# Kernel optimization log

Hardware: AMD Instinct MI355X
Metric: run time of the kernel (lower is better)

The kernel has to match this reference:

```python
import math
import jax, jax.numpy as jnp
from jax import lax
import numpy as np

D_MODEL = 1024
BATCH = 8
SEQ = 2048
DEPTH = 2

HEAD_DIM = 64
A_HEADS = 4
A_KV_HEADS = 2
B_HEADS = 6
C_HEADS = 6
D_MIX = (A_HEADS + B_HEADS + C_HEADS) * HEAD_DIM
D_FF = 2816
GRID_W = 64
ROPE_THETA = 10000.0
Q_BLOCK = 128
DIL_PAIRS = ((128, 1), (512, 4), (2048, 16))
REL_BUCKETS = 32
REL_MAX_DIST = 1024
CONV_K = 5
CHUNK = 64
NORM_EPS = 1e-6
NEG_INF = -1e30

A_QW = A_HEADS * HEAD_DIM
A_KVW = A_KV_HEADS * HEAD_DIM
B_W = B_HEADS * HEAD_DIM
C_W = C_HEADS * HEAD_DIM
IN_SIZES = (A_QW, A_KVW, A_KVW, B_W, B_W, B_W, C_W, C_W, C_W, C_W, 2 * C_HEADS, 2 * C_HEADS)
N_IN = sum(IN_SIZES)
IN_SPLITS = [int(s) for s in np.cumsum(IN_SIZES)[:-1]]


F32 = jnp.float32


def rms_norm(x, g):
    xf = x.astype(F32)
    y = xf * lax.rsqrt(jnp.mean(xf * xf, axis=-1, keepdims=True) + NORM_EPS)
    return (y * g.astype(F32)).astype(x.dtype)


def l2norm(x):
    return x * lax.rsqrt(jnp.sum(x * x, axis=-1, keepdims=True) + NORM_EPS)


def swiglu(x, wg, wu, wd):
    return (jax.nn.silu(x @ wg) * (x @ wu)) @ wd


def axial_rope(seq):
    rows = seq // GRID_W
    row = jnp.repeat(jnp.arange(rows), GRID_W).astype(F32)
    col = jnp.tile(jnp.arange(GRID_W), rows).astype(F32)
    n_freq = HEAD_DIM // 4
    inv = ROPE_THETA ** (-jnp.arange(n_freq, dtype=F32) / n_freq)
    ang = jnp.concatenate([row[:, None] * inv, col[:, None] * inv], axis=-1)
    return jnp.cos(ang), jnp.sin(ang)


def apply_rope(x, cos, sin):
    xf = x.astype(F32)
    half = HEAD_DIM // 2
    x1, x2 = xf[..., :half], xf[..., half:]
    c, s = cos[None, :, None, :], sin[None, :, None, :]
    return jnp.concatenate([x1 * c - x2 * s, x1 * s + x2 * c], axis=-1).astype(x.dtype)


def dense_gqa(q, k, v):
    B, S, Hq, D = q.shape
    Hkv = k.shape[2]
    G = Hq // Hkv
    nb = S // Q_BLOCK
    qb = q.reshape(B, nb, Q_BLOCK, Hkv, G, D).transpose(1, 0, 2, 3, 4, 5)

    def block(qi):
        s = jnp.einsum('bqhgd,bkhd->bhgqk', qi, k).astype(F32) * (D ** -0.5)
        p = jax.nn.softmax(s, axis=-1)
        return jnp.einsum('bhgqk,bkhd->bqhgd', p.astype(v.dtype), v)

    o = lax.map(block, qb)
    return o.transpose(1, 0, 2, 3, 4, 5).reshape(B, S, Hq * D)


def t5_bucket(rel):
    half = REL_BUCKETS // 2
    exact = half // 2
    sign = jnp.where(rel > 0, half, 0)
    n = jnp.abs(rel)
    nf = jnp.maximum(n, 1).astype(F32)
    large = exact + (jnp.log(nf / exact) / math.log(REL_MAX_DIST / exact) * (half - exact)).astype(jnp.int32)
    large = jnp.minimum(large, half - 1)
    return sign + jnp.where(n < exact, n, large)


def dilated_branch(q, k, v, rel_bias, window, dil):
    B, S, H, D = q.shape
    side = window // (2 * dil)
    blk = side
    L = S // dil
    nb = -(-L // blk)
    Lp = nb * blk

    def to_sub(x):
        x = x.reshape(B, L, dil, H, D).transpose(0, 2, 1, 3, 4)
        return jnp.pad(x, ((0, 0), (0, 0), (0, Lp - L), (0, 0), (0, 0)))

    def windows(x):
        xb = to_sub(x).reshape(B, dil, nb, blk, H, D)
        xb = jnp.pad(xb, ((0, 0), (0, 0), (1, 1), (0, 0), (0, 0), (0, 0)))
        return jnp.concatenate([xb[:, :, :-2], xb[:, :, 1:-1], xb[:, :, 2:]], axis=3)

    qs = to_sub(q).reshape(B, dil, nb, blk, H, D)
    kw, vw = windows(k), windows(v)
    s = jnp.einsum('brnqhd,brnkhd->brnhqk', qs, kw).astype(F32) * (D ** -0.5)
    qi = jnp.arange(blk)
    kj = jnp.arange(3 * blk)
    delta = kj[None, :] - blk - qi[:, None]
    key_sub = jnp.arange(nb)[:, None] * blk - blk + kj[None, :]
    mask = (jnp.abs(delta) <= side)[None] & ((key_sub >= 0) & (key_sub < L))[:, None, :]
    bias = rel_bias[t5_bucket(delta * dil)].astype(F32).transpose(2, 0, 1)
    s = jnp.where(mask[:, None], s + bias, NEG_INF)
    lse = jax.nn.logsumexp(s, axis=-1)
    p = jnp.exp(s - lse[..., None])
    o = jnp.einsum('brnhqk,brnkhd->brnqhd', p.astype(v.dtype), vw)
    o = o.reshape(B, dil, Lp, H, D)[:, :, :L].transpose(0, 2, 1, 3, 4).reshape(B, S, H, D)
    lse = lse.transpose(0, 1, 2, 4, 3).reshape(B, dil, Lp, H)[:, :, :L].transpose(0, 2, 1, 3).reshape(B, S, H)
    return o, lse


def dilated_mixture(q, k, v, rel_bias):
    outs, lses = [], []
    for window, dil in DIL_PAIRS:
        o, l = dilated_branch(q, k, v, rel_bias, window, dil)
        outs.append(o)
        lses.append(l)
    wts = jax.nn.softmax(jnp.stack(lses, axis=-1), axis=-1)
    o = jnp.einsum('bshgd,bshg->bshd', jnp.stack(outs, axis=3), wts.astype(outs[0].dtype))
    B, S, H, D = q.shape
    return o.reshape(B, S, H * D)


def short_conv(x, w):
    K, C = w.shape
    return lax.conv_general_dilated(x, w[:, None, :].astype(x.dtype), window_strides=(1,),
                                    padding=[(K // 2, K // 2)],
                                    dimension_numbers=('NWC', 'WIO', 'NWC'),
                                    feature_group_count=C)


def gated_delta_chunked(q, k, v, g, beta):
    B, H, S, Dk = q.shape
    Dv = v.shape[-1]
    N = S // CHUNK
    qc = q.reshape(B, H, N, CHUNK, Dk)
    kc = k.reshape(B, H, N, CHUNK, Dk)
    vc = v.reshape(B, H, N, CHUNK, Dv)
    gc = jnp.cumsum(g.reshape(B, H, N, CHUNK), axis=-1)
    bc = beta.reshape(B, H, N, CHUNK)
    tril = jnp.tril(jnp.ones((CHUNK, CHUNK), dtype=bool))
    strict = jnp.tril(jnp.ones((CHUNK, CHUNK), dtype=bool), -1)
    diff = gc[..., :, None] - gc[..., None, :]
    decay = jnp.where(tril, jnp.exp(jnp.where(tril, diff, 0.0)), 0.0)
    kb = kc * bc[..., None]
    vb = vc * bc[..., None]
    M = jnp.where(strict, jnp.einsum('bhnid,bhnjd->bhnij', kb, kc) * decay, 0.0)
    eye = jnp.eye(CHUNK, dtype=F32)
    T = lax.linalg.triangular_solve(eye + M, jnp.broadcast_to(eye, M.shape), left_side=True,
                                    lower=True, unit_diagonal=True)
    u = jnp.einsum('bhnij,bhnjv->bhniv', T, vb)
    w = jnp.einsum('bhnij,bhnjk->bhnik', T, kb * jnp.exp(gc)[..., None])
    a_intra = jnp.einsum('bhnid,bhnjd->bhnij', qc, kc) * decay

    def step(state, xs):
        q_i, k_i, u_i, w_i, g_i, a_i = xs
        v_new = u_i - jnp.einsum('bhck,bhkv->bhcv', w_i, state)
        o = (jnp.einsum('bhck,bhkv->bhcv', q_i * jnp.exp(g_i)[..., None], state)
             + jnp.einsum('bhij,bhjv->bhiv', a_i, v_new))
        g_last = g_i[..., -1:]
        state = (state * jnp.exp(g_last)[..., None]
                 + jnp.einsum('bhck,bhcv->bhkv', k_i * jnp.exp(g_last - g_i)[..., None], v_new))
        return state, o

    xs = tuple(jnp.moveaxis(t, 2, 0) for t in (qc, kc, u, w, gc, a_intra))
    state0 = jnp.zeros((B, H, Dk, Dv), F32)
    _, o = lax.scan(step, state0, xs)
    return jnp.moveaxis(o, 0, 2).reshape(B, H, S, Dv)


def gated_deltanet_bidir(cq, ck, cv, cz, cb, ca, conv_w, A_log, dt_bias, out_gain):
    B, S, _ = cq.shape
    qkv = jax.nn.silu(short_conv(jnp.concatenate([cq, ck, cv], axis=-1), conv_w)).astype(F32)
    q, k, v = jnp.split(qkv, 3, axis=-1)

    def heads(t):
        return t.reshape(B, S, C_HEADS, HEAD_DIM).transpose(0, 2, 1, 3)

    q = l2norm(heads(q)) * (HEAD_DIM ** -0.5)
    k = l2norm(heads(k))
    v = heads(v)
    beta = jax.nn.sigmoid(cb.astype(F32)).reshape(B, S, 2, C_HEADS).transpose(2, 0, 3, 1)
    g = (-jnp.exp(A_log.astype(F32))
         * jax.nn.softplus(ca.astype(F32).reshape(B, S, 2, C_HEADS) + dt_bias.astype(F32)))
    g = g.transpose(2, 0, 3, 1)
    flip = lambda t: jnp.flip(t, axis=2)
    qq = jnp.concatenate([q, flip(q)], axis=0)
    kk = jnp.concatenate([k, flip(k)], axis=0)
    vv = jnp.concatenate([v, flip(v)], axis=0)
    gg = jnp.concatenate([g[0], flip(g[1])], axis=0)
    bb = jnp.concatenate([beta[0], flip(beta[1])], axis=0)
    o = gated_delta_chunked(qq, kk, vv, gg, bb)
    o = o[:B] + flip(o[B:])
    o = rms_norm(o, out_gain) * jax.nn.silu(heads(cz.astype(F32)))
    return o.transpose(0, 2, 1, 3).reshape(B, S, C_W).astype(cq.dtype)


def hybrid_mixer(h, rel_bias, w_in, a_qn, a_kn, b_qn, b_kn, c_conv, c_A_log, c_dt_bias, c_out_norm, w_out):
    B, S, _ = h.shape
    proj = h @ w_in
    aq, ak, av, bq, bk, bv, cq, ck, cv, cz, cb, ca = jnp.split(proj, IN_SPLITS, axis=-1)
    cos, sin = axial_rope(S)
    aq = apply_rope(rms_norm(aq.reshape(B, S, A_HEADS, HEAD_DIM), a_qn), cos, sin)
    ak = apply_rope(rms_norm(ak.reshape(B, S, A_KV_HEADS, HEAD_DIM), a_kn), cos, sin)
    av = av.reshape(B, S, A_KV_HEADS, HEAD_DIM)
    out_a = dense_gqa(aq, ak, av)
    bq = rms_norm(bq.reshape(B, S, B_HEADS, HEAD_DIM), b_qn)
    bk = rms_norm(bk.reshape(B, S, B_HEADS, HEAD_DIM), b_kn)
    bv = bv.reshape(B, S, B_HEADS, HEAD_DIM)
    out_b = dilated_mixture(bq, bk, bv, rel_bias).astype(h.dtype)
    out_c = gated_deltanet_bidir(cq, ck, cv, cz, cb, ca, c_conv, c_A_log, c_dt_bias, c_out_norm)
    return jnp.concatenate([out_a, out_b, out_c], axis=-1) @ w_out


def setup_inputs(seed: int = 0) -> dict:
    key = jax.random.key(seed)
    ks = iter(jax.random.split(key, 40))
    L = DEPTH

    def nrm(shape, scale):
        return jax.random.normal(next(ks), shape, F32) * scale

    def gain(shape):
        return 1.0 + 0.02 * jax.random.normal(next(ks), shape, F32)

    x = nrm((BATCH, SEQ, D_MODEL), 1.0)
    rel_bias = nrm((REL_BUCKETS, B_HEADS), 0.5)
    ffn1_norm = gain((L, D_MODEL))
    ffn1_w_gate = nrm((L, D_MODEL, D_FF), D_MODEL ** -0.5)
    ffn1_w_up = nrm((L, D_MODEL, D_FF), D_MODEL ** -0.5)
    ffn1_w_down = nrm((L, D_FF, D_MODEL), D_FF ** -0.5)
    mix_norm = gain((L, D_MODEL))
    w_in = nrm((L, D_MODEL, N_IN), D_MODEL ** -0.5)
    a_q_norm = gain((L, HEAD_DIM))
    a_k_norm = gain((L, HEAD_DIM))
    b_q_norm = gain((L, HEAD_DIM))
    b_k_norm = gain((L, HEAD_DIM))
    c_conv = nrm((L, CONV_K, 3 * C_W), CONV_K ** -0.5)
    c_A_log = jnp.log(jax.random.uniform(next(ks), (L, 2, C_HEADS), F32, 1.0, 16.0))
    dt = jnp.exp(jax.random.uniform(next(ks), (L, 2, C_HEADS), F32, math.log(1e-3), math.log(1e-1)))
    c_dt_bias = dt + jnp.log(-jnp.expm1(-dt))
    c_out_norm = gain((L, HEAD_DIM))
    w_out = nrm((L, D_MIX, D_MODEL), D_MIX ** -0.5)
    ffn2_norm = gain((L, D_MODEL))
    ffn2_w_gate = nrm((L, D_MODEL, D_FF), D_MODEL ** -0.5)
    ffn2_w_up = nrm((L, D_MODEL, D_FF), D_MODEL ** -0.5)
    ffn2_w_down = nrm((L, D_FF, D_MODEL), D_FF ** -0.5)
    return {'x': x, 'rel_bias': rel_bias,
# ... rest of the reference not shown
```

## Files before the change

### kernel.hip

```cpp
#include <hip/hip_runtime.h>
#include <cstdio>
#include <cstdint>
#include <cstring>
constexpr int BATCH = 8, SEQ = 2048, DM = 1024, MT = BATCH * SEQ, DFF = 2816, NIN = 3224, NINP = 3328, NIN_MAIN = 3072, DEPTH = 2;
constexpr int NGU = 2 * DFF;
typedef unsigned short bf16;
typedef unsigned v4u __attribute__((ext_vector_type(4)));
typedef float f32x4 __attribute__((ext_vector_type(4)));
#define LAS __attribute__((address_space(3)))
#define GAS __attribute__((address_space(1)))

constexpr size_t MiB = 1u << 20;
constexpr size_t WS_CTL = 0, CTL_BYTES = 1 * MiB;
constexpr size_t WS_PB = 512 * 1024;
constexpr int PB_AQN = 0, PB_AKN = 64, PB_BQN = 128, PB_BKN = 192, PB_OUTG = 256, PB_ALOG = 320, PB_DTB = 332, PB_REFA = 344, PB_REFB = 345, PB_CONV = 384, PB_LAYER = 6144, PB_REL = 2 * PB_LAYER, PB_TB = PB_REL + 192, PB_FLOATS = PB_TB + 6 * 3 * 136;
constexpr size_t WS_SSQ = 1 * MiB;
constexpr size_t WS_W = 2 * MiB;
constexpr size_t W_GU = (size_t)NGU * DM * 2, W_D = (size_t)DM * DFF * 2, W_IN = (size_t)NINP * DM * 2, W_O = (size_t)DM * DM * 2;
constexpr size_t OFF_GU1 = 0, OFF_D1 = OFF_GU1 + W_GU, OFF_IN = OFF_D1 + W_D, OFF_O = OFF_IN + W_IN, OFF_GU2 = OFF_O + W_O, OFF_D2 = OFF_GU2 + W_GU, W_LAYER = OFF_D2 + W_D;
static_assert(W_LAYER * 2 == 83 * MiB, "weights");
constexpr size_t WS_HB = 85 * MiB;
constexpr size_t WS_R = 117 * MiB;
constexpr size_t WS_HID = WS_R;
constexpr size_t WS_QO = WS_R, WS_KA = WS_QO + 32 * MiB, WS_VA = WS_KA + 4 * MiB, WS_KB = WS_VA + 4 * MiB, WS_VB = WS_KB + 12 * MiB, WS_CR = WS_VB + 12 * MiB,
// ... 116 lines not shown
};

struct EpiResid {
    static constexpr bool PERM = false, AFTER_DRAIN = false; static constexpr int DUPN = (PROBE_EPI == 2) ? 1 : 0;
    const float* xin; float* fout; unsigned char* ws; float scale; int pad;
    __device__ __forceinline__ void operator()(const f32x4 (&acc)[2][2][4][2], const Unit& u, int wr, int wc, int fr, int fq, int ui, PG8_LAS unsigned char* lds) const {
        asm volatile("" : "+v"(fr), "+v"(fq));
        const int col0 = u.pn * BM + wc * 32 + 8 * fq; bf16_t* hb = (bf16_t*)(ws + WS_HB); float* ssq = (float*)(ws + WS_SSQ);
        const auto hbrs = __builtin_amdgcn_make_buffer_rsrc((void*)(ws + WS_HB), 0, MT * 1024 * 2, 0x00020000);
        const auto finish = [&](int ai, int m, const f32x4 (&h0)[2], const f32x4 (&h1)[2]) {
            const int row = u.pm * BM + ai * HALF + wr * 64 + m * 16 + fr;
            float ss = 0.f;
#pragma unroll
            for (int bj = 0; bj < 2; ++bj) {
                const size_t off = (size_t)row * 1024 + col0 + bj * HALF;
                const f32x4 o0 = h0[bj] + acc[ai][bj][m][0] * scale, o1 = h1[bj] + acc[ai][bj][m][1] * scale;
                if (fout) { *(f32x4*)(fout + off) = o0; *(f32x4*)(fout + off + 4) = o1; }
                else {
                    u32x4 w; w.x = cvt_pk_bf16(o0[0], o0[1]); w.y = cvt_pk_bf16(o0[2], o0[3]); w.z = cvt_pk_bf16(o1[0], o1[1]); w.w = cvt_pk_bf16(o1[2], o1[3]);
                    __builtin_amdgcn_raw_buffer_store_b128(w, hbrs, (unsigned)off * 2u, 0, 16);
                    ss += (o0[0] * o0[0] + o0[1] * o0[1]) + (o0[2] * o0[2] + o0[3] * o0[3]) + (o1[0] * o1[0] + o1[1] * o1[1]) + (o1[2] * o1[2] + o1[3] * o1[3]);
                }
            }
            if (!fout) { ss += __shfl_xor(ss, 16); ss += __shfl_xor(ss, 32); if (fq == 0) ssq[(size_t)row * 16 + u.pn * 4 + wc] = ss; }
        };
        if (xin) {
#pragma unroll
            for (int ai = 0; ai < 2; ++ai) {
                f32x4 pre[4][2][2];
#pragma unroll
                for (int m = 0; m < 4; ++m)
#pragma unroll
                    for (int bj = 0; bj < 2; ++bj) { const size_t off = (size_t)(u.pm * BM + ai * HALF + wr * 64 + m * 16 + fr) * 1024 + col0 + bj * HALF; pre[m][bj][0] = *(const f32x4*)(xin + off); pre[m][bj][1] = *(const f32x4*)(xin + off + 4); }
#pragma unroll
                for (int m = 0; m < 4; ++m) { const f32x4 h0[2] = {pre[m][0][0], pre[m][1][0]}, h1[2] = {pre[m][0][1], pre[m][1][1]}; finish(ai, m, h0, h1); }
                asm volatile("" ::: "memory");
            }
        } else {
            u32x4 praw[2][4][2];
#pragma unroll
            for (int ai = 0; ai < 2; ++ai)
#pragma unroll
                for (int m = 0; m < 4; ++m)
#pragma unroll
                    for (int bj = 0; bj < 2; ++bj) praw[ai][m][bj] = *(const u32x4*)(hb + (size_t)(u.pm * BM + ai * HALF + wr * 64 + m * 16 + fr) * 1024 + col0 + bj * HALF);
#pragma unroll
            for (int ai = 0; ai < 2; ++ai)
// ... 681 lines not shown
        for (int e = 0; e < 8; ++e) acc[e] = 0.f;
#pragma unroll
        for (int tp = 0; tp < 5; ++tp) { const u32x4 r = raw[k + tp];
#pragma unroll
            for (int e = 0; e < 4; ++e) { acc[2 * e] += __builtin_bit_cast(float, r[e] << 16) * w[tp][2 * e]; acc[2 * e + 1] += __builtin_bit_cast(float, r[e] & 0xffff0000u) * w[tp][2 * e + 1]; } }
        float ss = 0.f;
#pragma unroll
        for (int e = 0; e < 8; ++e) { acc[e] = acc[e] * __builtin_amdgcn_rcpf(1.0f + __expf(-acc[e])); ss += acc[e] * acc[e]; }
        float sc = 1.f;
        if (hs < 12) { ss += __shfl_xor(ss, 1); ss += __shfl_xor(ss, 2); ss += __shfl_xor(ss, 4); sc = __builtin_amdgcn_rsqf(ss + 1e-6f) * (hs < 6 ? 0.125f : 1.0f); }
        const u32x4 o = {cvtpk(acc[0] * sc, acc[1] * sc), cvtpk(acc[2] * sc, acc[3] * sc), cvtpk(acc[4] * sc, acc[5] * sc), cvtpk(acc[6] * sc, acc[7] * sc)};
        *(u32x4*)(dst + (rowb + t0 + k) * 384) = o;
    }
}

__device__ __forceinline__ void kk_tile(LAS unsigned char* lds, int p, int MF1, int tl, int lane);
constexpr int QS2 = 0, KS2 = 18432, AS2 = 36864, WS2 = 55296, US2 = 73728, UPB = 136, VS2 = US2 + 2 * 64 * UPB, MS1 = VS2 + 18432, TS1 = MS1 + 9216, TES1 = TS1 + 9216,
              GC2 = TES1 + 9216, BETA2 = GC2 + 512, EG2 = BETA2 + 512, EGL2 = EG2 + 512, LEND2 = EGL2 + 512;
static_assert(LEND2 <= 139264, "LDS (scan)");
__device__ __forceinline__ void kk_tile(LAS unsigned char* lds, int p, int MF1, int tl, int lane) {
    const int ti = tl >= 6 ? 3 : (tl >= 3 ? 2 : (tl >= 1 ? 1 : 0)), tj = tl - ti * (ti + 1) / 2, l15 = lane & 15, g = lane >> 4;
    const LAS unsigned char* ap = lds + KS2 + p * 9216 + (16 * ti + l15) * P + 16 * g; const LAS unsigned char* bp = lds + KS2 + p * 9216 + (16 * tj + l15) * P + 16 * g;
    f32x4v acc = (f32x4v){0.f, 0.f, 0.f, 0.f};
    acc = MFMA16(ld8(ap), ld8(bp), acc); acc = MFMA16(ld8(ap + 64), ld8(bp + 64), acc);
    const int j = 16 * tj + l15, i0 = 16 * ti + 4 * g;
    const float gcj = *(const LAS float*)(lds + GC2 + p * 256 + 4 * j), bj = *(const LAS float*)(lds + BETA2 + p * 256 + 4 * j);
    const f32x4v gci = *(const LAS f32x4v*)(lds + GC2 + p * 256 + 4 * i0);
#pragma unroll
    for (int e = 0; e < 4; ++e) { const int i = i0 + e;
        const float v = (i > j) ? acc[e] * __builtin_amdgcn_exp2f(gci[e] - gcj) * bj : 0.f;
        st_bf(lds + MS1 + i * P + 2 * j, v);
        if ((ti >> 1) == (tj >> 1)) *(LAS float*)(lds + MF1 + ((ti >> 1) * 1024 + (i & 31) * 32 + (j & 31)) * 4) = v; }
}
__device__ constexpr int sub_qoff(int r) { int s = 0; for (int q = 1; q < r; ++q) s += (q + 3) / 4; return s; }
__device__ __forceinline__ void scan_item(LAS unsigned char* lds, int item, int tid, unsigned char* ws, unsigned char* xs) {
    const int lane0 = tid & 63, wave = __builtin_amdgcn_readfirstlane(tid >> 6);
    int lane = lane0, r32 = lane & 31, hi = lane >> 5, g = lane >> 4, l15 = lane & 15;
#define CDN_IDS() do { lane = lane0; asm volatile("" : "+v"(lane)); r32 = lane & 31; hi = lane >> 5; g = lane >> 4; l15 = lane & 15; } while (0)
    const int dir = item & 1, bh = item >> 1, b = bh / 6, h = bh % 6;
    const size_t rowbase = (size_t)b * SEQ;
    const bf16* QN = (const bf16*)(xs + XS_QN) + h * 64; const bf16* KN = (const bf16*)(xs + XS_KN) + h * 64; const bf16* VC = (const bf16*)(ws + WS_VC) + h * 64;
    const float* GT = (const float*)(ws + WS_GT);
    bf16* OUT = dir ? ((bf16*)(ws + WS_QO) + 640 + h * 64) : ((bf16*)(ws + WS_CF) + h * 64); const int opitch = dir ? 1024 : 384;
    for (int i = tid; i < 36864 / 16; i += 512) *(LAS u32x4*)(lds + AS2 + i * 16) = (u32x4){0u, 0u, 0u, 0u};
    for (int i = tid; i < 27648 / 16; i += 512) *(LAS u32x4*)(lds + MS1 + i * 16) = (u32x4){0u, 0u, 0u, 0u};
    f32x4v St[4];
#pragma unroll
    for (int t = 0; t < 4; ++t) St[t] = (f32x4v){0.f, 0.f, 0.f, 0.f};
    const int prow = (tid >> 3) & 31, pc16 = tid & 7;
    u32x4 nq0 = {0u, 0u, 0u, 0u}, nq1 = nq0, nk0 = nq0, nk1 = nq0, nv0 = nq0, nv1 = nq0; float ng = 0.f, nb = 0.f;
#define CDN_PREFETCH(n) do { if (wave < 4) { const int c_ = dir ? 31 - (n) : (n); const size_t t0_ = rowbase + 64 * c_ + (dir ? 63 - prow : prow), t1_ = rowbase + 64 * c_ + (dir ? 31 - prow : 32 + prow); \
        nq0 = *(const u32x4*)(QN + t0_ * 384 + pc16 * 8); nk0 = *(const u32x4*)(KN + t0_ * 384 + pc16 * 8); nv0 = *(const u32x4*)(VC + t0_ * 384 + pc16 * 8); \
        nq1 = *(const u32x4*)(QN + t1_ * 384 + pc16 * 8); nk1 = *(const u32x4*)(KN + t1_ * 384 + pc16 * 8); nv1 = *(const u32x4*)(VC + t1_ * 384 + pc16 * 8); \
        if (wave == 3) { const size_t tg_ = rowbase + 64 * c_ + (dir ? 63 - lane0 : lane0); ng = GT[tg_ * 32 + 12 + dir * 6 + h]; nb = GT[tg_ * 32 + dir * 6 + h]; } } } while (0)
#define CDN_STAGE(pp) do { if (wave < 4) { \
        *(LAS u32x4*)(lds + QS2 + (pp) * 9216 + prow * P + pc16 * 16) = nq0; *(LAS u32x4*)(lds + QS2 + (pp) * 9216 + (32 + prow) * P + pc16 * 16) = nq1; \
        *(LAS u32x4*)(lds + KS2 + (pp) * 9216 + prow * P + pc16 * 16) = nk0; *(LAS u32x4*)(lds + KS2 + (pp) * 9216 + (32 + prow) * P + pc16 * 16) = nk1; \
        *(LAS u32x4*)(lds + VS2 + (pp) * 9216 + prow * P + pc16 * 16) = nv0; *(LAS u32x4*)(lds + VS2 + (pp) * 9216 + (32 + prow) * P + pc16 * 16) = nv1; \
        if (wave == 3) { float x = ng; \
            _Pragma("unroll") for (int off = 1; off < 64; off <<= 1) { const float y = __shfl_up(x, off); if (lane0 >= off) x += y; } \
            const float tot = __shfl(x, 63); const float x2 = x * 1.4426950408889634f, t2 = tot * 1.4426950408889634f; \
            *(LAS float*)(lds + GC2 + (pp) * 256 + 4 * lane0) = x2; *(LAS float*)(lds + BETA2 + (pp) * 256 + 4 * lane0) = nb; \
            *(LAS float*)(lds + EG2 + (pp) * 256 + 4 * lane0) = __builtin_amdgcn_exp2f(x2); *(LAS float*)(lds + EGL2 + (pp) * 256 + 4 * lane0) = __builtin_amdgcn_exp2f(t2 - x2); } } } while (0)
    CDN_PREFETCH(0);
    CDN_STAGE(0);
    CDN_PREFETCH(1);
    __syncthreads();
#pragma unroll 1
    for (int it = 0; it <= 32; ++it) {
        const int p = it & 1, q = p ^ 1;
        const int MF1 = US2 + p * 64 * UPB;
        CDN_IDS();
        bf16x8 vs0 = {0, 0, 0, 0, 0, 0, 0, 0}, vs1 = vs0, vb0 = vs0, vb1 = vs0, Sb0 = vs0, Sb1 = vs0;
        if (wave >= 4) {
            if (it < 32) { kk_tile(lds, p, MF1, wave - 4, lane); kk_tile(lds, p, MF1, wave, lane); }
        } else {
#pragma unroll 1
            for (int rp_ = 0; rp_ < (PROBE_STAGE == 6 ? 2 : 1); ++rp_)
            if (it >= 1) {
                const int e = 16 * wave + l15, n = it - 1;
                const LAS unsigned char* Qb = lds + QS2 + q * 9216; const LAS unsigned char* Kb = lds + KS2 + q * 9216; const LAS unsigned char* Ab = lds + AS2 + q * 9216;
                const LAS unsigned char* Wb = lds + WS2 + q * 9216; const LAS unsigned char* Ub = lds + US2 + q * 64 * UPB; const LAS unsigned char* EGb = lds + EG2 + q * 256; const LAS unsigned char* ELb = lds + EGL2 + q * 256;
                Sb0 = pack8(St[0][0], St[0][1], St[0][2], St[0][3], St[1][0], St[1][1], St[1][2], St[1][3]);
                Sb1 = pack8(St[2][0], St[2][1], St[2][2], St[2][3], St[3][0], St[3][1], St[3][2], St[3][3]);
                f32x4v vn[4];
#pragma unroll
                for (int t4 = 0; t4 < 4; ++t4) {
                    const LAS unsigned char* wp = Wb + (4 * g + (l15 >> 2)) * P + (16 * t4 + 4 * (l15 & 3)) * 2;
                    f32x4v acc = (f32x4v){0.f, 0.f, 0.f, 0.f};
                    acc = MFMA16(cat4(vtr(wp), vtr(wp + 16 * P)), Sb0, acc);
                    acc = MFMA16(cat4(vtr(wp + 32 * P), vtr(wp + 48 * P)), Sb1, acc);
                    const unsigned long long uu = *(const LAS unsigned long long*)(Ub + e * UPB + 2 * (16 * t4 + 4 * g));
                    const f32x4v u = {__builtin_bit_cast(float, (unsigned)uu << 16), __builtin_bit_cast(float, (unsigned)uu & 0xffff0000u), __builtin_bit_cast(float, (unsigned)(uu >> 32) << 16), __builtin_bit_cast(float, (unsigned)(uu >> 32) & 0xffff0000u)};
                    vn[t4] = u - acc;
                }
                vb0 = pack8(vn[0][0], vn[0][1], vn[0][2], vn[0][3], vn[1][0], vn[1][1], vn[1][2], vn[1][3]);
                vb1 = pack8(vn[2][0], vn[2][1], vn[2][2], vn[2][3], vn[3][0], vn[3][1], vn[3][2], vn[3][3]);
                f32x4v el[4];
#pragma unroll
                for (int t4 = 0; t4 < 4; ++t4) el[t4] = *(const LAS f32x4v*)(ELb + 4 * (16 * t4 + 4 * g));
                vs0 = pack8(vn[0][0] * el[0][0], vn[0][1] * el[0][1], vn[0][2] * el[0][2], vn[0][3] * el[0][3], vn[1][0] * el[1][0], vn[1][1] * el[1][1], vn[1][2] * el[1][2], vn[1][3] * el[1][3]);
                vs1 = pack8(vn[2][0] * el[2][0], vn[2][1] * el[2][1], vn[2][2] * el[2][2], vn[2][3] * el[2][3], vn[3][0] * el[3][0], vn[3][1] * el[3][1], vn[3][2] * el[3][2], vn[3][3] * el[3][3]);
            }
            if (it < 32 && wave == 3) { CDN_IDS(); kk_tile(lds, p, MF1, 8, lane); kk_tile(lds, p, MF1, 9, lane); }
        }
        __syncthreads();
        CDN_IDS();
        if (wave < 4 && it >= 1) {
            {   const int n = it - 1;
                const LAS unsigned char* Qb = lds + QS2 + q * 9216; const LAS unsigned char* Ab = lds + AS2 + q * 9216; const LAS unsigned char* EGb = lds + EG2 + q * 256;
                const int c = dir ? 31 - n : n;
#pragma unroll
                for (int t4 = 0; t4 < 4; ++t4) {
                    const LAS unsigned char* qp = Qb + (16 * t4 + l15) * P + 8 * g; const LAS unsigned char* ap = Ab + (4 * g + (l15 >> 2)) * P + (16 * t4 + 4 * (l15 & 3)) * 2;
                    f32x4v acc = (f32x4v){0.f, 0.f, 0.f, 0.f};
                    acc = MFMA16(Sb0, ld44(qp, qp + 32), acc);
                    acc = MFMA16(Sb1, ld44(qp + 64, qp + 96), acc);
                    const float egi = *(const LAS float*)(EGb + 4 * (16 * t4 + l15));
                    acc = acc * egi;
                    acc = MFMA16(vb0, cat4(vtr(ap), vtr(ap + 16 * P)), acc);
                    acc = MFMA16(vb1, cat4(vtr(ap + 32 * P), vtr(ap + 48 * P)), acc);
                    {   const int i = 16 * t4 + l15; const size_t tok = rowbase + 64 * c + (dir ? 63 - i : i);
                        *(unsigned long long*)(OUT + tok * opitch + 16 * wave + 4 * g) = (unsigned long long)cvtpk(acc[0], acc[1]) | ((unsigned long long)cvtpk(acc[2], acc[3]) << 32); }
                }
            }
            const LAS unsigned char* Kb = lds + KS2 + q * 9216; const float egL = *(const LAS float*)(lds + EG2 + q * 256 + 4 * 63);
#pragma unroll
            for (int t = 0; t < 4; ++t) {
                const LAS unsigned char* kp = Kb + (4 * g + (l15 >> 2)) * P + (16 * t + 4 * (l15 & 3)) * 2;
                f32x4v acc = St[t] * egL;
                acc = MFMA16(cat4(vtr(kp), vtr(kp + 16 * P)), vs0, acc);
                acc = MFMA16(cat4(vtr(kp + 32 * P), vtr(kp + 48 * P)), vs1, acc);
                St[t] = acc;
            }
        }
        if (it < 32 && (wave == 4 || wave == 5)) {
            const int B = wave - 4;
            if (lane < 32) {
                float x[16];
                const LAS float* mf = (const LAS float*)(lds + MF1) + B * 1024 + (g & 1) * (16 * 32 + 16);
                f32x4v mq[36];
#pragma unroll
                for (int r = 1; r < 16; ++r)
#pragma unroll
                    for (int k4 = 0; k4 * 4 < r; ++k4) mq[sub_qoff(r) + k4] = *(const LAS f32x4v*)(mf + r * 32 + 4 * k4);
                asm volatile("s_waitcnt lgkmcnt(0)" ::: "memory");
#define CDN_FNMA(a, mm, xx) asm("v_fma_f32 %0, -%1, %2, %0" : "+v"(a) : "v"(mm), "v"(xx))
#pragma unroll
                for (int r = 0; r < 16; ++r) {
                    float a0 = (r == l15) ? 1.f : 0.f, a1 = 0.f, a2 = 0.f, a3 = 0.f;
#pragma unroll
                    for (int k4 = 0; k4 * 4 < r; ++k4) { const f32x4v mr = mq[sub_qoff(r) + k4];
                        if (4 * k4 + 0 < r) CDN_FNMA(a0, mr[0], x[4 * k4 + 0]); if (4 * k4 + 1 < r) CDN_FNMA(a1, mr[1], x[4 * k4 + 1]); if (4 * k4 + 2 < r) CDN_FNMA(a2, mr[2], x[4 * k4 + 2]); if (4 * k4 + 3 < r) CDN_FNMA(a3, mr[3], x[4 * k4 + 3]); }
                    x[r] = (a0 + a1) + (a2 + a3);
                }
#undef CDN_FNMA
                const int jc0 = 32 * B + lane; const float eg0 = *(const LAS float*)(lds + EG2 + p * 256 + 4 * jc0);
#pragma unroll
                for (int r = 0; r < 16; ++r) { const int i = 32 * B + 16 * (g & 1) + r; st_bf2(lds + TS1 + i * P + 2 * jc0, lds + TES1 + i * P + 2 * jc0, x[r], x[r] * eg0); }
            }
            const bool valid = r32 < 16;
            f32x16 zero;
#pragma unroll
            for (int r = 0; r < 16; ++r) zero[r] = 0.f;
            bf16x8 af = ld8(lds + MS1 + (32 * B + 16 + l15) * P + (32 * B + 8 * hi) * 2);
            if (!valid) af = (bf16x8){0, 0, 0, 0, 0, 0, 0, 0};
            const LAS unsigned char* tp = lds + TS1 + (32 * B + 8 * hi + (l15 >> 2)) * P + (32 * B + 16 * ((lane >> 4) & 1) + 4 * (lane & 3)) * 2;
            const bf16x8 bf = cat4(vtr(tp), vtr(tp + 4 * P));
            const f32x16 X = MFMA32(af, bf, zero);
            const LAS unsigned char* t11 = lds + TS1 + (32 * B + 16 + l15) * P + (32 * B + 16 + 4 * hi) * 2;
            bf16x8 a2 = ld44(t11, t11 + 16);
            if (!valid) a2 = (bf16x8){0, 0, 0, 0, 0, 0, 0, 0};
            const f32x16 Y = MFMA32(a2, pack8(X[0], X[1], X[2], X[3], X[4], X[5], X[6], X[7]), zero);
            const int jc = 32 * B + r32; const float egj = *(const LAS float*)(lds + EG2 + p * 256 + 4 * (jc & 63));
            if (valid) {
#pragma unroll
                for (int r = 0; r < 8; ++r) { const int i = 32 * B + 16 + crow(r, hi); st_bf2(lds + TS1 + i * P + 2 * jc, lds + TES1 + i * P + 2 * jc, -Y[r], -Y[r] * egj); }
            }
        }
        __syncthreads();
        CDN_IDS();
        if (it < 32 && wave < 3) {
                const int I = wave > 0, J = wave > 1;
                f32x16 acc;
#pragma unroll
                for (int r = 0; r < 16; ++r) acc[r] = 0.f;
                const LAS unsigned char* ap = lds + QS2 + p * 9216 + (32 * I + r32) * P + 16 * hi; const LAS unsigned char* bp = lds + KS2 + p * 9216 + (32 * J + r32) * P + 16 * hi;
#pragma unroll
                for (int s = 0; s < 4; ++s) acc = MFMA32(ld8(ap + 32 * s), ld8(bp + 32 * s), acc);
                const int j = 32 * J + r32; const float gcj = *(const LAS float*)(lds + GC2 + p * 256 + 4 * j);
#pragma unroll
                for (int q4 = 0; q4 < 4; ++q4) {
                    const int i0 = 32 * I + 8 * q4 + 4 * hi; const f32x4v gci = *(const LAS f32x4v*)(lds + GC2 + p * 256 + 4 * i0);
                    float av[4];
#pragma unroll
                    for (int e = 0; e < 4; ++e) { const int i = i0 + e; av[e] = (i >= j) ? acc[4 * q4 + e] * __builtin_amdgcn_exp2f(gci[e] - gcj) : 0.f; }
                    *(LAS unsigned long long*)(lds + AS2 + p * 9216 + j * P + 2 * i0) = (unsigned long long)cvtpk(av[0], av[1]) | ((unsigned long long)cvtpk(av[2], av[3]) << 32);
                }
            }
        if (it + 1 < 32) { CDN_STAGE(q); if (it + 2 < 32) CDN_PREFETCH(it + 2); }
        if (it < 32 && wave >= 4) {
            const int ct = wave - 4; const int R = ct < 2 ? VS2 + p * 9216 : KS2 + p * 9216, coff = 32 * (ct & 1), TA = ct < 2 ? TS1 : TES1;
            const LAS unsigned char* rp = lds + R + (8 * hi + (l15 >> 2)) * P + (coff + 16 * ((lane >> 4) & 1) + 4 * (lane & 3)) * 2;
            f32x16 X0, Y, Z;
#pragma unroll
            for (int r = 0; r < 16; ++r) { X0[r] = 0.f; Y[r] = 0.f; Z[r] = 0.f; }
#pragma unroll
            for (int s = 0; s < 2; ++s) X0 = MFMA32(ld8(lds + TA + r32 * P + (16 * s + 8 * hi) * 2), cat4(vtr(rp + 16 * s * P), vtr(rp + (16 * s + 4) * P)), X0);
#pragma unroll
            for (int s = 0; s < 2; ++s) Z = MFMA32(ld8(lds + TA + (32 + r32) * P + (32 + 16 * s + 8 * hi) * 2), cat4(vtr(rp + (32 + 16 * s) * P), vtr(rp + (32 + 16 * s + 4) * P)), Z);
            { const LAS unsigned char* mp = lds + MS1 + (32 + r32) * P + 8 * hi;
              Y = MFMA32(ld44(mp, mp + 16), pack8(X0[0], X0[1], X0[2], X0[3], X0[4], X0[5], X0[6], X0[7]), Y);
              Y = MFMA32(ld44(mp + 32, mp + 48), pack8(X0[8], X0[9], X0[10], X0[11], X0[12], X0[13], X0[14], X0[15]), Y); }
            { const LAS unsigned char* t1 = lds + TS1 + (32 + r32) * P + 64 + 8 * hi;
              Z = MFMA32(ld44(t1, t1 + 16), pack8(-Y[0], -Y[1], -Y[2], -Y[3], -Y[4], -Y[5], -Y[6], -Y[7]), Z);
              Z = MFMA32(ld44(t1 + 32, t1 + 48), pack8(-Y[8], -Y[9], -Y[10], -Y[11], -Y[12], -Y[13], -Y[14], -Y[15]), Z); }
            const int col = coff + r32;
#pragma unroll
            for (int half = 0; half < 2; ++half)
#pragma unroll
                for (int q4 = 0; q4 < 4; ++q4) {
                    const int i0 = 32 * half + 8 * q4 + 4 * hi; const f32x4v bi = *(const LAS f32x4v*)(lds + BETA2 + p * 256 + 4 * i0);
// ... 117 lines not shown
        } else {
            XB_SPIN(xb_ld(&bar[XB_XGEN(b.x)]) == gen, bar);
            __builtin_amdgcn_fence(__ATOMIC_ACQUIRE, "agent");
            asm volatile("s_waitcnt vmcnt(0)" ::: "memory");
        }
    }
    __syncthreads();
}
constexpr int RING_BYTES = 139264, LDSCTL_OFF = RING_BYTES, MISC_OFF = LDSCTL_OFF + 320, LDS_BYTES = 147456;
constexpr int CW_TMO = 0, CW_BAR = 4096;
typedef GAS unsigned gu32;
#define RLX_AGENT __ATOMIC_RELAXED, __HIP_MEMORY_SCOPE_AGENT
#ifndef PROBE_MASK
#define PROBE_MASK 0
#endif
constexpr int popc9(int m) { int c = 0; for (int k = 0; k < 9; ++k) c += (m >> k) & 1; return c; }
constexpr int PH_PER_LAYER = 9 + popc9(PROBE_MASK), NPHASE = 1 + PH_PER_LAYER * DEPTH;
__device__ __forceinline__ int dup_at(int p) { int q = 0; for (int k = 0; k < 9; ++k) { const int n = 1 + ((PROBE_MASK >> k) & 1); if (p < q + n) return p - q; q += n; } return 0; }
#ifndef PROBE_SUB
#define PROBE_SUB 0
#endif
__device__ __forceinline__ int kind_at(int p) { int q = 0; for (int k = 0; k < 9; ++k) { const int n = 1 + ((PROBE_MASK >> k) & 1); if (p < q + n) return k; q += n; } return 8; }

__device__ __forceinline__ int mk_lane_id() { int l; asm volatile("v_mbcnt_lo_u32_b32 %0, -1, 0\n\tv_mbcnt_hi_u32_b32 %0, -1, %0" : "=v"(l)); return l; }
__global__ void __launch_bounds__(512, 2) mk_fwd(MKArgs a) {
    extern __shared__ __attribute__((aligned(16))) unsigned char lds_raw[];
    LAS unsigned char* lds = (LAS unsigned char*)lds_raw;
    volatile LAS unsigned* MISC = (volatile LAS unsigned*)(lds + MISC_OFF);
    const int tid0 = threadIdx.x;
    const int wave0 = __builtin_amdgcn_readfirstlane(tid0 >> 6);
    const int G = gridDim.x;
    unsigned char* ws = a.ws;
    for (int u = tid0; u < (LDS_BYTES - LDSCTL_OFF) / 4; u += 512) ((LAS unsigned*)(lds + LDSCTL_OFF))[u] = 0u;
    __syncthreads();
    const int lo = a.ph_lo, hi = a.ph_hi;
    XcdBarrier bar = xcd_barrier_post((unsigned*)(ws + WS_CTL) + CW_BAR + lo * 4096, MISC + 8);
#pragma unroll 1
    for (int ph = lo; ph < hi; ++ph) {
#define MK_TID() (wave0 * 64 + mk_lane_id())
        const int wave = wave0;
        int bid = blockIdx.x; asm volatile("" : "+s"(bid));
        const int l = ph == 0 ? 0 : (ph - 1) / PH_PER_LAYER, kind = ph == 0 ? -1 : kind_at((ph - 1) % PH_PER_LAYER);
        bf16* HB = (bf16*)(ws + WS_HB); bf16* HID = (bf16*)(ws + WS_HID);
        unsigned char* wl = ws + WS_W + (size_t)l * W_LAYER;
        const float* pb = (const float*)(ws + WS_PB) + l * PB_LAYER;
        if (kind == -1) {
#ifndef PROBE_PRO
#define PROBE_PRO 0
#endif
#pragma unroll 1
            for (int rep = 0; rep <= PROBE_PRO; ++rep)
            prologue_phase((const CAS cfp*)__builtin_amdgcn_kernarg_segment_ptr(), ws, lds, bid * 8 + wave, G * 8, wave, mk_lane_id());
        } else if (kind == 0 || kind == 7) {
            pg8::Gemm g{HB, (const bf16*)(wl + (kind ? OFF_GU2 : OFF_GU1)), MT, NGU, DM}; pg8::SplitOrder S; S.init(MT, NGU, G, bid);
            pg8::EpiSwiGLU E{ws, DFF, 0}; E.tbl = pg8::fill_rstd(lds, S, (const float*)(ws + WS_SSQ), MK_TID(), 8);
            pg8::gemm_phase<pg8::EpiSwiGLU, pg8::SplitOrder, true, true, true>(lds, g, S, E, MK_TID());
        } else if (kind == 1 || kind == 8) {
            pg8::Gemm g{HID, (const bf16*)(wl + (kind == 8 ? OFF_D2 : OFF_D1)), MT, DM, DFF}; pg8::StaticOrder S; S.init(MT, DM, G, bid);
            pg8::EpiResid E{(l == 0 && kind == 1) ? a.in[0] : nullptr, (l == DEPTH - 1 && kind == 8) ? a.out : nullptr, ws, 0.5f, 0};
            pg8::gemm_phase<pg8::EpiResid, pg8::StaticOrder, true, true>(lds, g, S, E, MK_TID());
        } else if (kind == 2) {
            pg8::Gemm g{HB, (const bf16*)(wl + OFF_IN), MT, NIN_MAIN, DM}; pg8::StaticOrder S; S.init(MT, NIN_MAIN, G, bid);
            pg8::EpiInProj E{ws, l, 0, 0}; pg8::fill_params<int>(lds, pb, MK_TID()); E.tbl = pg8::fill_rstd(lds, S, (const float*)(ws + WS_SSQ), MK_TID(), 6);
            pg8::gemm_phase<pg8::EpiInProj, pg8::StaticOrder, true, true>(lds, g, S, E, MK_TID());
        } else if (kind == 3) {
#pragma unroll 1
            for (int it = bid * 8 + wave; it < 256 * 18; it += G * 8) cdn::prep_item(it, mk_lane_id(), ws, (unsigned char*)a.out, pb + PB_CONV);
            if (l == 0) {   const float refA = pb[PB_REFA];
#pragma unroll 1
                for (int ia = bid; ia < 256; ia += G) att::itemA(lds, ia, MK_TID(), ws, refA, (bf16*)(ws + WS_QO), 1024);
            }
        } else if (kind == 4) {
            const float refB = pb[PB_REFB]; const float* tbg = (const float*)(ws + WS_PB) + PB_TB;
            const int isdup = dup_at((ph - 1) % PH_PER_LAYER); const bool do_scan = !(isdup && PROBE_SUB == 2), do_b = !(isdup && PROBE_SUB == 1);
            if (do_scan) {
#pragma unroll 1
            for (int it = bid; it < 96; it += G) cdn::scan_item(lds, it, MK_TID(), ws, (unsigned char*)a.out);
            }
            const int nbw = G > 96 ? G - 96 : G, st = G > 96 ? bid - 96 : bid;
            if (st >= 0 && do_b) {
                {
                    pg8::Gemm g{HB, (const bf16*)(wl + OFF_IN) + (size_t)NIN_MAIN * DM, MT, 256, DM}; pg8::StaticOrder S; S.init(MT, 256, nbw > 96 ? nbw - 96 : nbw, nbw > 96 ? (st >= 96 ? st - 96 : 1 << 20) : st);
                    pg8::EpiInProj E{ws, l, 48, 0}; pg8::fill_params<int>(lds, pb, MK_TID()); E.tbl = pg8::fill_rstd(lds, S, (const float*)(ws + WS_SSQ), MK_TID(), 6);
                    pg8::gemm_phase<pg8::EpiInProj, pg8::StaticOrder, true, true>(lds, g, S, E, MK_TID());
                }
                if (l != 0) { const float refA = pb[PB_REFA];
#pragma unroll 1
                    for (int ia = st; ia < 256; ia += nbw) att::itemA(lds, ia, MK_TID(), ws, refA, (bf16*)(ws + WS_QO), 1024); }
                att::fill_tables(lds, tbg, MK_TID());
                {   bf16* const Pb[3] = {(bf16*)(ws + WS_P0), (bf16*)(ws + WS_P1), (bf16*)(ws + WS_P2)};
                    float* const Lb[3] = {(float*)((unsigned char*)a.out + XS_L0), (float*)((unsigned char*)a.out + XS_L1), (float*)((unsigned char*)a.out + XS_L2)};
#pragma unroll 1
                    for (int ib = st; ib < 768; ib += nbw) att::itemB(lds, ib, MK_TID(), ws, refB, Pb, Lb);
                }
                if (l == 0 && dup_at((ph - 1) % PH_PER_LAYER) == 0)
                    convert_weights((const CAS cfp*)__builtin_amdgcn_kernarg_segment_ptr(), ws, lds, st * 8 + wave, nbw * 8, wave, mk_lane_id(), 1);
            }
        } else if (kind == 5) {
            const bool scr5 = (PROBE_MASK & 32) && dup_at((ph - 1) % PH_PER_LAYER) == 0;
            cdn::finalize_bc(bid * 512 + MK_TID(), G * 512, ws, (unsigned char*)a.out, pb + PB_OUTG, scr5 ? (bf16*)(ws + WS_VC) : (bf16*)(ws + WS_QO) + 256, scr5 ? (bf16*)(ws + WS_VC) : (bf16*)(ws + WS_QO) + 640, scr5 ? 384 : 1024);
        } else {
            pg8::Gemm g{(const bf16*)(ws + WS_QO), (const bf16*)(wl + OFF_O), MT, DM, DM}; pg8::StaticOrder S; S.init(MT, DM, G, bid);
            pg8::EpiResid E{nullptr, nullptr, ws, 1.0f, 0};
            pg8::gemm_phase<pg8::EpiResid, pg8::StaticOrder, true, true>(lds, g, S, E, MK_TID());
        }
        if (ph + 1 < hi) xcd_barrier(bar);
    }
}

extern "C" void kernel_launch(void* const* d_in, const int* in_sizes, int n_in, void* d_out, int out_size, void* d_ws, size_t ws_size, hipStream_t stream) {
    static int grid = 0;
    if (grid == 0) {
        if (n_in != 21 || out_size != MT * DM || ws_size < WS_END) { fprintf(stderr, "kernel_launch: unexpected problem shape (n_in %d out %d ws %zu)\n", n_in, out_size, ws_size); grid = -1; return; }
        int dev = 0, cus = 0, per_cu = 0;
        if (hipGetDevice(&dev) != hipSuccess || hipDeviceGetAttribute(&cus, hipDeviceAttributeMultiprocessorCount, dev) != hipSuccess) { grid = -1; return; }
        if (hipFuncSetAttribute((const void*)mk_fwd, hipFuncAttributeMaxDynamicSharedMemorySize, LDS_BYTES) != hipSuccess) { fprintf(stderr, "kernel_launch: hipFuncSetAttribute failed\n"); grid = -1; return; }
        if (hipOccupancyMaxActiveBlocksPerMultiprocessor(&per_cu, (const void*)mk_fwd, 512, LDS_BYTES) != hipSuccess || per_cu < 1) { fprintf(stderr, "kernel_launch: occupancy query says %d\n", per_cu); per_cu = 1; }
        (void)hipGetLastError();
        grid = cus;
    }
    if (grid < 0) return;
    (void)hipMemsetAsync((char*)d_ws + WS_CTL, 0, WS_PB, stream);
    MKArgs a; memset(&a, 0, sizeof a);
    for (int i = 0; i < 21; ++i) a.in[i] = (const float*)d_in[i];
    a.out = (float*)d_out; a.ws = (unsigned char*)d_ws;
    a.ph_lo = 0; a.ph_hi = NPHASE;
    hipLaunchKernelGGL(mk_fwd, dim3(grid), dim3(512), LDS_BYTES, stream, a);
}
```

Before: 1.677 ms.

## Replace grid barriers with row-dependency counters and dynamic attention queue

Between chained GEMM phases, the full XCD barrier is replaced by per-row-block dependency counters, so each block waits only on the rows its next units consume. The attention phase also gains an atomic work queue that interleaves itemA, itemB and weight-conversion items, and the scan kernel's kk_tile is transposed for vectorized LDS stores, with tile assignment rebalanced and one __syncthreads removed. A cache-policy store for the ssq write is added as well. These changes aim to cut barrier idle time and load imbalance, at the risk of memory-ordering bugs from the finer-grained synchronization.

```diff
diff --git a/kernel.hip b/kernel.hip
--- a/kernel.hip
+++ b/kernel.hip
@@ -162,7 +162,7 @@
                     ss += (o0[0] * o0[0] + o0[1] * o0[1]) + (o0[2] * o0[2] + o0[3] * o0[3]) + (o1[0] * o1[0] + o1[1] * o1[1]) + (o1[2] * o1[2] + o1[3] * o1[3]);
                 }
             }
-            if (!fout) { ss += __shfl_xor(ss, 16); ss += __shfl_xor(ss, 32); if (fq == 0) ssq[(size_t)row * 16 + u.pn * 4 + wc] = ss; }
+            if (!fout) { ss += __shfl_xor(ss, 16); ss += __shfl_xor(ss, 32); if (fq == 0) { float* sp_ = ssq + (size_t)row * 16 + u.pn * 4 + wc; asm volatile("global_store_dword %0, %1, off sc1\n\ts_nop 0" :: "v"(sp_), "v"(ss) : "memory"); } }
         };
         if (xin) {
 #pragma unroll
@@ -890,15 +890,15 @@
     const int ti = tl >= 6 ? 3 : (tl >= 3 ? 2 : (tl >= 1 ? 1 : 0)), tj = tl - ti * (ti + 1) / 2, l15 = lane & 15, g = lane >> 4;
     const LAS unsigned char* ap = lds + KS2 + p * 9216 + (16 * ti + l15) * P + 16 * g; const LAS unsigned char* bp = lds + KS2 + p * 9216 + (16 * tj + l15) * P + 16 * g;
     f32x4v acc = (f32x4v){0.f, 0.f, 0.f, 0.f};
-    acc = MFMA16(ld8(ap), ld8(bp), acc); acc = MFMA16(ld8(ap + 64), ld8(bp + 64), acc);
-    const int j = 16 * tj + l15, i0 = 16 * ti + 4 * g;
-    const float gcj = *(const LAS float*)(lds + GC2 + p * 256 + 4 * j), bj = *(const LAS float*)(lds + BETA2 + p * 256 + 4 * j);
-    const f32x4v gci = *(const LAS f32x4v*)(lds + GC2 + p * 256 + 4 * i0);
-#pragma unroll
-    for (int e = 0; e < 4; ++e) { const int i = i0 + e;
-        const float v = (i > j) ? acc[e] * __builtin_amdgcn_exp2f(gci[e] - gcj) * bj : 0.f;
-        st_bf(lds + MS1 + i * P + 2 * j, v);
-        if ((ti >> 1) == (tj >> 1)) *(LAS float*)(lds + MF1 + ((ti >> 1) * 1024 + (i & 31) * 32 + (j & 31)) * 4) = v; }
+    acc = MFMA16(ld8(bp), ld8(ap), acc); acc = MFMA16(ld8(bp + 64), ld8(ap + 64), acc);
+    const int i = 16 * ti + l15, j0 = 16 * tj + 4 * g;
+    const float gci = *(const LAS float*)(lds + GC2 + p * 256 + 4 * i);
+    const f32x4v gcj = *(const LAS f32x4v*)(lds + GC2 + p * 256 + 4 * j0), bj = *(const LAS f32x4v*)(lds + BETA2 + p * 256 + 4 * j0);
+    f32x4v v;
+#pragma unroll
+    for (int e = 0; e < 4; ++e) v[e] = (i > j0 + e) ? acc[e] * __builtin_amdgcn_exp2f(gci - gcj[e]) * bj[e] : 0.f;
+    *(LAS unsigned long long*)(lds + MS1 + i * P + 2 * j0) = (unsigned long long)cvtpk(v[0], v[1]) | ((unsigned long long)cvtpk(v[2], v[3]) << 32);
+    if (ti == tj) *(LAS f32x4v*)(lds + MF1 + ((ti >> 1) * 1024 + (i & 31) * 32 + (j0 & 31)) * 4) = v;
 }
 __device__ constexpr int sub_qoff(int r) { int s = 0; for (int q = 1; q < r; ++q) s += (q + 3) / 4; return s; }
 __device__ __forceinline__ void scan_item(LAS unsigned char* lds, int item, int tid, unsigned char* ws, unsigned char* xs) {
@@ -941,7 +941,12 @@
         CDN_IDS();
         bf16x8 vs0 = {0, 0, 0, 0, 0, 0, 0, 0}, vs1 = vs0, vb0 = vs0, vb1 = vs0, Sb0 = vs0, Sb1 = vs0;
         if (wave >= 4) {
-            if (it < 32) { kk_tile(lds, p, MF1, wave - 4, lane); kk_tile(lds, p, MF1, wave, lane); }
+            if (it < 32) {
+                if (wave == 4) { kk_tile(lds, p, MF1, 0, lane); kk_tile(lds, p, MF1, 2, lane); kk_tile(lds, p, MF1, 1, lane); }
+                else if (wave == 5) { kk_tile(lds, p, MF1, 5, lane); kk_tile(lds, p, MF1, 9, lane); kk_tile(lds, p, MF1, 8, lane); }
+                else if (wave == 6) { kk_tile(lds, p, MF1, 3, lane); kk_tile(lds, p, MF1, 4, lane); }
+                else { kk_tile(lds, p, MF1, 6, lane); kk_tile(lds, p, MF1, 7, lane); }
+            }
         } else {
 #pragma unroll 1
             for (int rp_ = 0; rp_ < (PROBE_STAGE == 6 ? 2 : 1); ++rp_)
@@ -970,9 +975,7 @@
                 vs0 = pack8(vn[0][0] * el[0][0], vn[0][1] * el[0][1], vn[0][2] * el[0][2], vn[0][3] * el[0][3], vn[1][0] * el[1][0], vn[1][1] * el[1][1], vn[1][2] * el[1][2], vn[1][3] * el[1][3]);
                 vs1 = pack8(vn[2][0] * el[2][0], vn[2][1] * el[2][1], vn[2][2] * el[2][2], vn[2][3] * el[2][3], vn[3][0] * el[3][0], vn[3][1] * el[3][1], vn[3][2] * el[3][2], vn[3][3] * el[3][3]);
             }
-            if (it < 32 && wave == 3) { CDN_IDS(); kk_tile(lds, p, MF1, 8, lane); kk_tile(lds, p, MF1, 9, lane); }
-        }
-        __syncthreads();
+        }
         CDN_IDS();
         if (wave < 4 && it >= 1) {
             {   const int n = it - 1;
@@ -1004,7 +1007,7 @@
         }
         if (it < 32 && (wave == 4 || wave == 5)) {
             const int B = wave - 4;
-            if (lane < 32) {
+            {
                 float x[16];
                 const LAS float* mf = (const LAS float*)(lds + MF1) + B * 1024 + (g & 1) * (16 * 32 + 16);
                 f32x4v mq[36];
@@ -1023,9 +1026,11 @@
                     x[r] = (a0 + a1) + (a2 + a3);
                 }
 #undef CDN_FNMA
-                const int jc0 = 32 * B + lane; const float eg0 = *(const LAS float*)(lds + EG2 + p * 256 + 4 * jc0);
-#pragma unroll
-                for (int r = 0; r < 16; ++r) { const int i = 32 * B + 16 * (g & 1) + r; st_bf2(lds + TS1 + i * P + 2 * jc0, lds + TES1 + i * P + 2 * jc0, x[r], x[r] * eg0); }
+                const int jc0 = 32 * B + (lane & 31); const float eg0 = *(const LAS float*)(lds + EG2 + p * 256 + 4 * jc0);
+                const bool up = lane >= 32;
+#pragma unroll
+                for (int r8 = 0; r8 < 8; ++r8) { const float xv = up ? x[8 + r8] : x[r8]; const int i = 32 * B + 16 * (g & 1) + (up ? 8 : 0) + r8;
+                    st_bf2(lds + TS1 + i * P + 2 * jc0, lds + TES1 + i * P + 2 * jc0, xv, xv * eg0); }
             }
             const bool valid = r32 < 16;
             f32x16 zero;
@@ -1039,14 +1044,18 @@
             const LAS unsigned char* t11 = lds + TS1 + (32 * B + 16 + l15) * P + (32 * B + 16 + 4 * hi) * 2;
             bf16x8 a2 = ld44(t11, t11 + 16);
             if (!valid) a2 = (bf16x8){0, 0, 0, 0, 0, 0, 0, 0};
-            const f32x16 Y = MFMA32(a2, pack8(X[0], X[1], X[2], X[3], X[4], X[5], X[6], X[7]), zero);
-            const int jc = 32 * B + r32; const float egj = *(const LAS float*)(lds + EG2 + p * 256 + 4 * (jc & 63));
+            const f32x16 Y = MFMA32(pack8(X[0], X[1], X[2], X[3], X[4], X[5], X[6], X[7]), a2, zero);
             if (valid) {
-#pragma unroll
-                for (int r = 0; r < 8; ++r) { const int i = 32 * B + 16 + crow(r, hi); st_bf2(lds + TS1 + i * P + 2 * jc, lds + TES1 + i * P + 2 * jc, -Y[r], -Y[r] * egj); }
-            }
-        }
-        __syncthreads();
+                const int i = 32 * B + 16 + l15;
+#pragma unroll
+                for (int h2 = 0; h2 < 2; ++h2) {
+                    const int jc0 = 32 * B + 8 * h2 + 4 * hi; const f32x4v egj = *(const LAS f32x4v*)(lds + EG2 + p * 256 + 4 * jc0);
+                    const float y0 = -Y[4 * h2 + 0], y1 = -Y[4 * h2 + 1], y2 = -Y[4 * h2 + 2], y3 = -Y[4 * h2 + 3];
+                    *(LAS unsigned long long*)(lds + TS1 + i * P + 2 * jc0) = (unsigned long long)cvtpk(y0, y1) | ((unsigned long long)cvtpk(y2, y3) << 32);
+                    *(LAS unsigned long long*)(lds + TES1 + i * P + 2 * jc0) = (unsigned long long)cvtpk(y0 * egj[0], y1 * egj[1]) | ((unsigned long long)cvtpk(y2 * egj[2], y3 * egj[3]) << 32);
+                }
+            }
+        }
         CDN_IDS();
         if (it < 32 && wave < 3) {
                 const int I = wave > 0, J = wave > 1;
@@ -1066,6 +1075,8 @@
                     *(LAS unsigned long long*)(lds + AS2 + p * 9216 + j * P + 2 * i0) = (unsigned long long)cvtpk(av[0], av[1]) | ((unsigned long long)cvtpk(av[2], av[3]) << 32);
                 }
             }
+        __syncthreads();
+        CDN_IDS();
         if (it + 1 < 32) { CDN_STAGE(q); if (it + 2 < 32) CDN_PREFETCH(it + 2); }
         if (it < 32 && wave >= 4) {
             const int ct = wave - 4; const int R = ct < 2 ? VS2 + p * 9216 : KS2 + p * 9216, coff = 32 * (ct & 1), TA = ct < 2 ? TS1 : TES1;
@@ -1229,6 +1240,12 @@
 #endif
 __device__ __forceinline__ int kind_at(int p) { int q = 0; for (int k = 0; k < 9; ++k) { const int n = 1 + ((PROBE_MASK >> k) & 1); if (p < q + n) return k; q += n; } return 8; }
 
+constexpr int CW_DEP = 32768;
+template <class F> __device__ __forceinline__ void units_of(int kind, int G, int bid, F f) {
+    pg8::Unit u;
+    if (kind == 0 || kind == 7) { pg8::SplitOrder S; S.init(MT, NGU, G, bid); for (int i = 0; S.next(i, u); ++i) f(u); }
+    else { pg8::StaticOrder S; S.init(MT, kind == 2 ? NIN_MAIN : DM, G, bid); for (int i = 0; S.next(i, u); ++i) f(u); }
+}
 __device__ __forceinline__ int mk_lane_id() { int l; asm volatile("v_mbcnt_lo_u32_b32 %0, -1, 0\n\tv_mbcnt_hi_u32_b32 %0, -1, %0" : "=v"(l)); return l; }
 __global__ void __launch_bounds__(512, 2) mk_fwd(MKArgs a) {
     extern __shared__ __attribute__((aligned(16))) unsigned char lds_raw[];
@@ -1242,6 +1259,7 @@
     __syncthreads();
     const int lo = a.ph_lo, hi = a.ph_hi;
     XcdBarrier bar = xcd_barrier_post((unsigned*)(ws + WS_CTL) + CW_BAR + lo * 4096, MISC + 8);
+    unsigned dep_target = 0u;
 #pragma unroll 1
     for (int ph = lo; ph < hi; ++ph) {
 #define MK_TID() (wave0 * 64 + mk_lane_id())
@@ -1285,6 +1303,7 @@
             for (int it = bid; it < 96; it += G) cdn::scan_item(lds, it, MK_TID(), ws, (unsigned char*)a.out);
             }
             const int nbw = G > 96 ? G - 96 : G, st = G > 96 ? bid - 96 : bid;
+            const bool dynq = (G == 256) && PROBE_MASK == 0;
             if (st >= 0 && do_b) {
                 {
                     pg8::Gemm g{HB, (const bf16*)(wl + OFF_IN) + (size_t)NIN_MAIN * DM, MT, 256, DM}; pg8::StaticOrder S; S.init(MT, 256, nbw > 96 ? nbw - 96 : nbw, nbw > 96 ? (st >= 96 ? st - 96 : 1 << 20) : st);
@@ -1294,15 +1313,35 @@
                 if (l != 0) { const float refA = pb[PB_REFA];
 #pragma unroll 1
                     for (int ia = st; ia < 256; ia += nbw) att::itemA(lds, ia, MK_TID(), ws, refA, (bf16*)(ws + WS_QO), 1024); }
+            }
+            if (do_b && (st >= 0 || dynq)) {
                 att::fill_tables(lds, tbg, MK_TID());
-                {   bf16* const Pb[3] = {(bf16*)(ws + WS_P0), (bf16*)(ws + WS_P1), (bf16*)(ws + WS_P2)};
-                    float* const Lb[3] = {(float*)((unsigned char*)a.out + XS_L0), (float*)((unsigned char*)a.out + XS_L1), (float*)((unsigned char*)a.out + XS_L2)};
+                bf16* const Pb[3] = {(bf16*)(ws + WS_P0), (bf16*)(ws + WS_P1), (bf16*)(ws + WS_P2)};
+                float* const Lb[3] = {(float*)((unsigned char*)a.out + XS_L0), (float*)((unsigned char*)a.out + XS_L1), (float*)((unsigned char*)a.out + XS_L2)};
+                if (dynq) {
+                    const int NA = 0, NB = NA + 768, NQ = NB + (l == 0 ? 640 : 0); const float refA = pb[PB_REFA];
+                    unsigned* qctr = (unsigned*)(ws + WS_CTL) + 96 + 16 * l; volatile LAS unsigned* QW = MISC + 16;
+                    unsigned nx = 0u;
+                    if (MK_TID() == 0) { nx = xb_add(qctr, 1u); QW[0] = nx; }
+                    __syncthreads();
+                    int ib = __builtin_amdgcn_readfirstlane((int)QW[0]);
+#pragma unroll 1
+                    while (ib < NQ) {
+                        if (MK_TID() == 0) nx = xb_add(qctr, 1u);
+                        if (ib < NA) att::itemA(lds, ib, MK_TID(), ws, refA, (bf16*)(ws + WS_QO), 1024);
+                        else if (ib < NB) att::itemB(lds, ib - NA, MK_TID(), ws, refB, Pb, Lb);
+                        else { convert_weights((const CAS cfp*)__builtin_amdgcn_kernarg_segment_ptr(), ws, lds, (ib - NB) * 8 + wave, 640 * 8, wave, mk_lane_id(), 1); __syncthreads(); }
+                        if (MK_TID() == 0) QW[0] = nx;
+                        __syncthreads();
+                        ib = __builtin_amdgcn_readfirstlane((int)QW[0]);
+                    }
+                } else {
 #pragma unroll 1
                     for (int ib = st; ib < 768; ib += nbw) att::itemB(lds, ib, MK_TID(), ws, refB, Pb, Lb);
                 }
-                if (l == 0 && dup_at((ph - 1) % PH_PER_LAYER) == 0)
-                    convert_weights((const CAS cfp*)__builtin_amdgcn_kernarg_segment_ptr(), ws, lds, st * 8 + wave, nbw * 8, wave, mk_lane_id(), 1);
-            }
+            }
+            if (!dynq && st >= 0 && do_b && l == 0 && dup_at((ph - 1) % PH_PER_LAYER) == 0)
+                convert_weights((const CAS cfp*)__builtin_amdgcn_kernarg_segment_ptr(), ws, lds, st * 8 + wave, nbw * 8, wave, mk_lane_id(), 1);
         } else if (kind == 5) {
             const bool scr5 = (PROBE_MASK & 32) && dup_at((ph - 1) % PH_PER_LAYER) == 0;
             cdn::finalize_bc(bid * 512 + MK_TID(), G * 512, ws, (unsigned char*)a.out, pb + PB_OUTG, scr5 ? (bf16*)(ws + WS_VC) : (bf16*)(ws + WS_QO) + 256, scr5 ? (bf16*)(ws + WS_VC) : (bf16*)(ws + WS_QO) + 640, scr5 ? 384 : 1024);
@@ -1311,7 +1350,24 @@
             pg8::EpiResid E{nullptr, nullptr, ws, 1.0f, 0};
             pg8::gemm_phase<pg8::EpiResid, pg8::StaticOrder, true, true>(lds, g, S, E, MK_TID());
         }
-        if (ph + 1 < hi) xcd_barrier(bar);
+        if (ph + 1 < hi) {
+            const int kn = kind_at(ph % PH_PER_LAYER);
+            const bool chain = (kind == 0 && kn == 1) || (kind == 1 && kn == 2) || (kind == 6 && kn == 7) || (kind == 7 && kn == 8) || (kind == 8 && kn == 0);
+            if (chain) {
+                dep_target += (kind == 0 || kind == 7) ? 2u * (NGU / 256) : 2u * (DM / 256);
+                asm volatile("s_waitcnt vmcnt(0)" ::: "memory");
+                __syncthreads();
+                if (MK_TID() == 0) {
+                    unsigned* dep = (unsigned*)(ws + WS_CTL) + CW_DEP; unsigned* barw = bar.bar;
+                    units_of(kind, G, bid, [&](const pg8::Unit& u) { (void)xb_add(dep + 64 * u.pm, u.hm ? 1u : 2u); });
+                    const unsigned tgt = dep_target;
+                    units_of(kn, G, bid, [&](const pg8::Unit& u) { XB_SPIN(xb_ld(dep + 64 * u.pm) < tgt, barw); });
+                    __builtin_amdgcn_fence(__ATOMIC_ACQUIRE, "agent");
+                    asm volatile("s_waitcnt vmcnt(0)" ::: "memory");
+                }
+                __syncthreads();
+            } else xcd_barrier(bar);
+        }
     }
 }
 
```

After: 1.673 ms, median of 2. Within noise of the previous version (-0.3%).
